# Optimization experiments

Hardware: AMD Instinct MI355X
Metric: run time of the kernel (lower is better)

Reference implementation:

```python
import jax, jax.numpy as jnp
from jax import lax

D_MODEL = 1024
BATCH = 16
SEQ = 4096
DEPTH = 4

GRID_W = 64
CTX_LEN = 256
N_MIXERS = 2
N_GLA_LAYERS = (DEPTH + 1) // 2
N_MLA_LAYERS = DEPTH // 2
EPS = 1e-6

GLA_HEADS = 4
GLA_DK = D_MODEL // 2 // GLA_HEADS
GLA_DV = D_MODEL // GLA_HEADS
GLA_GATE_RANK = 16
GLA_GATE_NORMALIZER = 16.0
GLA_CHUNK = 64
GLA_IN = 2 * GLA_HEADS * GLA_DK + 2 * GLA_HEADS * GLA_DV

MLA_HEADS = 8
MLA_NOPE = 128
MLA_ROPE = 64
MLA_QK = MLA_NOPE + MLA_ROPE
MLA_V = 128
MLA_Q_RANK = 384
MLA_KV_RANK = 256
MLA_DOWN = MLA_Q_RANK + MLA_KV_RANK + MLA_ROPE
ROPE_THETA = 10000.0
ROPE_FREQS = MLA_ROPE // 4
Q_BLOCK = 128

D_FF = 2816
CONV_W = 3


def rmsnorm(x, g):
    xf = x.astype(jnp.float32)
    y = xf * lax.rsqrt(jnp.mean(xf * xf, axis=-1, keepdims=True) + EPS)
    return (y * g.astype(jnp.float32)).astype(x.dtype)


def ada_modulation(cond, w, b):
    m = jax.nn.silu(cond) @ w + b
    return jnp.split(m, 6, axis=-1)


def modulate(x, g, shift, scale):
    return rmsnorm(x, g) * (1 + scale[..., None, :]) + shift[..., None, :]


def axial_rope_tables(length):
    rows = length // GRID_W
    t = jnp.arange(rows * GRID_W)
    row = (t // GRID_W).astype(jnp.float32)
    col = (t % GRID_W).astype(jnp.float32)
    inv = ROPE_THETA ** (-jnp.arange(ROPE_FREQS, dtype=jnp.float32) / ROPE_FREQS)
    ang = jnp.stack([row[:, None] * inv, col[:, None] * inv], axis=1)
    return jnp.cos(ang)[:, None], jnp.sin(ang)[:, None]


def apply_axial_rope(x, cos, sin):
    xr = x.astype(jnp.float32).reshape(*x.shape[:-1], 2, 2, ROPE_FREQS)
    x1, x2 = xr[..., 0, :], xr[..., 1, :]
    out = jnp.stack([x1 * cos - x2 * sin, x1 * sin + x2 * cos], axis=-2)
    return out.reshape(x.shape).astype(x.dtype)


def gla_project(h, w_in):
    B, L, _ = h.shape
    q, k, v, r = jnp.split(h @ w_in, [GLA_HEADS * GLA_DK, 2 * GLA_HEADS * GLA_DK,
                                      2 * GLA_HEADS * GLA_DK + GLA_HEADS * GLA_DV], axis=-1)
    q = q.reshape(B, L, GLA_HEADS, GLA_DK) * (GLA_DK ** -0.5)
    k = k.reshape(B, L, GLA_HEADS, GLA_DK)
    v = v.reshape(B, L, GLA_HEADS, GLA_DV)
    return q, k, v, r


def gla_log_decay(h, w1, w2, b):
    z = ((h @ w1) @ w2 + b).astype(jnp.float32)
    return (jax.nn.log_sigmoid(z) / GLA_GATE_NORMALIZER).reshape(*h.shape[:-1], GLA_HEADS, GLA_DK)


def gla_chunked(q, k, v, g, s0):
    B, L, H, _ = q.shape
    n = L // GLA_CHUNK
    def chunks(a):
        return a.reshape(B, n, GLA_CHUNK, H, a.shape[-1]).astype(jnp.float32)
    qc, kc, vc, gc = chunks(q), chunks(k), chunks(v), chunks(g)
    b = jnp.cumsum(gc, axis=2)
    b_last = b[:, :, -1:]
    q_dec = qc * jnp.exp(b)
    k_intra = kc * jnp.exp(-b)
    k_state = kc * jnp.exp(b_last - b)
    mask = jnp.tril(jnp.ones((GLA_CHUNK, GLA_CHUNK), dtype=bool))
    scores = jnp.where(mask, jnp.einsum('bnthd,bnshd->bnhts', q_dec, k_intra), 0.0)
    o_intra = jnp.einsum('bnhts,bnshv->bnthv', scores, vc)

    def step(S, xs):
        qd, ks, vv, bl = xs
        o = jnp.einsum('bthd,bhdv->bthv', qd, S)
        S = S * jnp.exp(bl)[..., None] + jnp.einsum('bthd,bthv->bhdv', ks, vv)
        return S, o

    xs = (jnp.moveaxis(q_dec, 1, 0), jnp.moveaxis(k_state, 1, 0),
          jnp.moveaxis(vc, 1, 0), jnp.moveaxis(b_last[:, :, 0], 1, 0))
    s_final, o_inter = lax.scan(step, s0.astype(jnp.float32), xs)
    o = o_intra + jnp.moveaxis(o_inter, 0, 1)
    return o.reshape(B, L, H, v.shape[-1]).astype(v.dtype), s_final


def gla_bidirectional(q, k, v, g_fwd, g_bwd, s_fwd0, s_bwd0):
    o_f, s_f = gla_chunked(q, k, v, g_fwd, s_fwd0)
    flip = lambda a: jnp.flip(a, axis=1)
    o_b, s_b = gla_chunked(flip(q), flip(k), flip(v), flip(g_bwd), s_bwd0)
    return o_f + flip(o_b), s_f, s_b


def gla_output(o, r, out_norm, w_out):
    B, L = o.shape[:2]
    o = rmsnorm(o, out_norm).reshape(B, L, GLA_HEADS * GLA_DV)
    return (o * jax.nn.silu(r)) @ w_out


def gla_mixer(h, hc, w_in, gate_w1, gate_w2, gate_b, out_norm, w_out, need_ctx_out):
    B = h.shape[0]
    s0 = jnp.zeros((B, GLA_HEADS, GLA_DK, GLA_DV), jnp.float32)
    qc, kc, vc, rc = gla_project(hc, w_in)
    gfc = gla_log_decay(hc, gate_w1[0], gate_w2[0], gate_b[0])
    gbc = gla_log_decay(hc, gate_w1[1], gate_w2[1], gate_b[1])
    oc, s_fwd, s_bwd = gla_bidirectional(qc, kc, vc, gfc, gbc, s0, s0)
    q, k, v, r = gla_project(h, w_in)
    gf = gla_log_decay(h, gate_w1[0], gate_w2[0], gate_b[0])
    gb = gla_log_decay(h, gate_w1[1], gate_w2[1], gate_b[1])
    o, _, _ = gla_bidirectional(q, k, v, gf, gb, s_fwd, s_bwd)
    out = gla_output(o, r, out_norm, w_out)
    out_c = gla_output(oc, rc, out_norm, w_out) if need_ctx_out else None
    return out, out_c


def split_norm(t, g):
    return jnp.concatenate([rmsnorm(t[..., :MLA_NOPE], g[:MLA_NOPE]),
                            rmsnorm(t[..., MLA_NOPE:], g[MLA_NOPE:])], axis=-1)


def mla_qkv(h, w_down, q_lora_norm, kv_lora_norm, w_uq, w_ukv, q_norm, k_norm, rope, want_q):
    B, L, _ = h.shape
    c_q, c_kv, k_pe = jnp.split(h @ w_down, [MLA_Q_RANK, MLA_Q_RANK + MLA_KV_RANK], axis=-1)
    kv = (rmsnorm(c_kv, kv_lora_norm) @ w_ukv).reshape(B, L, MLA_HEADS, MLA_NOPE + MLA_V)
    k_nope, v = kv[..., :MLA_NOPE], kv[..., MLA_NOPE:]
    k_nope = rmsnorm(k_nope, k_norm[:MLA_NOPE])
    k_pe = rmsnorm(k_pe, k_norm[MLA_NOPE:])[:, :, None, :]
    if rope is not None:
        k_pe = apply_axial_rope(k_pe, *rope)
    k = jnp.concatenate([k_nope, jnp.broadcast_to(k_pe, (B, L, MLA_HEADS, MLA_ROPE))], axis=-1)
    q = None
    if want_q:
        q = split_norm((rmsnorm(c_q, q_lora_norm) @ w_uq).reshape(B, L, MLA_HEADS, MLA_QK), q_norm)
        if rope is not None:
            q = jnp.concatenate([q[..., :MLA_NOPE], apply_axial_rope(q[..., MLA_NOPE:], *rope)], axis=-1)
    return q, k, v


def block_softmax_attention(q, k, v):
    B, L, H, Dh = q.shape
    nb = L // Q_BLOCK
    scale = Dh ** -0.5
    qb = jnp.moveaxis(q.reshape(B, nb, Q_BLOCK, H, Dh), 1, 0)
    def one(qblk):
        s = jnp.einsum('bqhd,bkhd->bhqk', qblk, k).astype(jnp.float32) * scale
        p = jax.nn.softmax(s, axis=-1).astype(v.dtype)
        return jnp.einsum('bhqk,bkhv->bqhv', p, v)
    o = lax.map(one, qb)
    return jnp.moveaxis(o, 0, 1).reshape(B, L, H, v.shape[-1])


def mla_mixer(h, hc, w_down, q_lora_norm, kv_lora_norm, w_uq, w_ukv, q_norm, k_norm, w_out, rope, need_ctx_out):
    B, L, _ = h.shape
    qc, kc, vc = mla_qkv(hc, w_down, q_lora_norm, kv_lora_norm, w_uq, w_ukv, q_norm, k_norm, None, need_ctx_out)
    q, k, v = mla_qkv(h, w_down, q_lora_norm, kv_lora_norm, w_uq, w_ukv, q_norm, k_norm, rope, True)
    o = block_softmax_attention(q, jnp.concatenate([kc, k], axis=1), jnp.concatenate([vc, v], axis=1))
    out = o.reshape(B, L, MLA_HEADS * MLA_V) @ w_out
    out_c = None
    if need_ctx_out:
        oc = block_softmax_attention(qc, kc, vc)
        out_c = oc.reshape(B, hc.shape[1], MLA_HEADS * MLA_V) @ w_out
    return out, out_c


def depthwise_conv3(u, w, b):
    up = jnp.pad(u, ((0, 0), (1, 1), (0, 0)))
    return up[:, :-2] * w[0] + up[:, 1:-1] * w[1] + up[:, 2:] * w[2] + b


def conv_ffn(h, w_up, conv_w, conv_b, w_down):
    u = depthwise_conv3(h @ w_up, conv_w, conv_b)
    a, g = jnp.split(u, 2, axis=-1)
    return (jax.nn.silu(g) * a) @ w_down


def setup_inputs(seed: int = 0) -> dict:
    key = jax.random.key(seed)
    ks = jax.random.split(key, 32)
    nrm = lambda k, shape, s: jax.random.normal(k, shape, jnp.float32) * s
    gain = lambda k, shape: 1.0 + 0.05 * jax.random.normal(k, shape, jnp.float32)
    return {
        'x': nrm(ks[0], (BATCH, SEQ, D_MODEL), 1.0),
        'c': nrm(ks[1], (BATCH, D_MODEL), 1.0),
        'ctx': nrm(ks[2], (BATCH, CTX_LEN, D_MODEL), 1.0),
        'c_ctx': nrm(ks[3], (D_MODEL,), 1.0),
        'w_ada': nrm(ks[4], (DEPTH, D_MODEL, 6 * D_MODEL), 0.5 * D_MODEL ** -0.5),
        'b_ada': nrm(ks[5], (DEPTH, 6 * D_MODEL), 0.02),
        'norm_mix': gain(ks[6], (DEPTH, D_MODEL)),
        'norm_ffn': gain(ks[7], (DEPTH, D_MODEL)),
        'gla_w_in': nrm(ks[8], (N_GLA_LAYERS, D_MODEL, GLA_IN), D_MODEL ** -0.5),
        'gla_gate_w1': nrm(ks[9], (N_GLA_LAYERS, 2, D_MODEL, GLA_GATE_RANK), D_MODEL ** -0.5),
        'gla_gate_w2': nrm(ks[10], (N_GLA_LAYERS, 2, GLA_GATE_RANK, GLA_HEADS * GLA_DK), GLA_GATE_RANK ** -0.5),
        'gla_gate_b': nrm(ks[11], (N_GLA_LAYERS, 2, GLA_HEADS * GLA_DK), 0.1),
        'gla_out_norm': gain(ks[12], (N_GLA_LAYERS, GLA_DV)),
        'gla_w_out': nrm(ks[13], (N_GLA_LAYERS, GLA_HEADS * GLA_DV, D_MODEL), (GLA_HEADS * GLA_DV) ** -0.5),
        'mla_w_down': nrm(ks[14], (N_MLA_LAYERS, D_MODEL, MLA_DOWN), D_MODEL ** -0.5),
        'mla_q_lora_norm': gain(ks[15], (N_MLA_LAYERS, MLA_Q_RANK)),
        'mla_kv_lora_norm': gain(ks[16], (N_MLA_LAYERS, MLA_KV_RANK)),
        'mla_w_uq': nrm(ks[17], (N_MLA_LAYERS, MLA_Q_RANK, MLA_HEADS * MLA_QK), MLA_Q_RANK ** -0.5),
        'mla_w_ukv': nrm(ks[18], (N_MLA_LAYERS, MLA_KV_RANK, MLA_HEADS * (MLA_NOPE + MLA_V)), MLA_KV_RANK ** -0.5),
        'mla_q_norm': gain(ks[19], (N_MLA_LAYERS, MLA_QK)),
        'mla_k_norm': gain(ks[20], (N_MLA_LAYERS, MLA_QK)),
        'mla_w_out': nrm(ks[21], (N_MLA_LAYERS, MLA_HEADS * MLA_V, D_MODEL), (MLA_HEADS * MLA_V) ** -0.5),
        'ffn_w_up': nrm(ks[22], (DEPTH, D_MODEL, 2 * D_FF), D_MODEL ** -0.5),
        'ffn_conv_w': nrm(ks[23], (DEPTH, CONV_W, 2 * D_FF), CONV_W ** -0.5),
        'ffn_conv_b': nrm(ks[24], (DEPTH, 2 * D_FF), 0.02),
        'ffn_w_down': nrm(ks[25], (DEPTH, D_FF, D_MODEL), D_FF ** -0.5),
    }


def reference(x, c, ctx, c_ctx, w_ada, b_ada, norm_mix, norm_ffn,
              gla_w_in, gla_gate_w1, gla_gate_w2, gla_gate_b, gla_out_norm, gla_w_out,
              mla_w_down, mla_q_lora_norm, mla_kv_lora_norm, mla_w_uq, mla_w_ukv,
              mla_q_norm, mla_k_norm, mla_w_out,
              ffn_w_up, ffn_conv_w, ffn_conv_b, ffn_w_down):
    rope = axial_rope_tables(x.shape[1])
    xc = ctx
    for i in range(DEPTH):
        last = i == DEPTH - 1
        j = i // N_MIXERS
        sh1, sc1, g1, sh2, sc2, g2 = ada_modulation(c, w_ada[i], b_ada[i])
        csh1, csc1, cg1, csh2, csc2, cg2 = ada_modulation(c_ctx, w_ada[i], b_ada[i])
# ... rest of the reference not shown
```

## Files before the change

kernel.hip:

```cpp
#include <hip/hip_runtime.h>
#include <hip/hip_cooperative_groups.h>
#include <cstdio>
#include <cstdint>
namespace cg = cooperative_groups;

#ifndef MK_MULTI
#define MK_MULTI 0
#endif

#define LAS __attribute__((address_space(3)))
#define DI __device__ __forceinline__
typedef unsigned short bf16_t;
typedef short bf16x8 __attribute__((ext_vector_type(8)));
typedef short s16x4 __attribute__((ext_vector_type(4)));
typedef float f32x2 __attribute__((ext_vector_type(2)));
typedef float f32x4 __attribute__((ext_vector_type(4)));
typedef float f32x16 __attribute__((ext_vector_type(16)));
typedef unsigned u32x2 __attribute__((ext_vector_type(2)));
typedef unsigned u32x4 __attribute__((ext_vector_type(4)));

constexpr int DM = 1024, NB = 16, SEQ = 4096, CTXL = 256;
constexpr int TL = NB * SEQ, TC = NB * CTXL, MR = TL + TC;
constexpr int KEYS = CTXL + SEQ;
constexpr int DFF = 2816, DFFH = 1408;
// ... 22 lines not shown
constexpr size_t WS_XC = WS_BAR + 16384;
constexpr size_t WS_H = WS_XC + (size_t)TC * 1024 * 4;
constexpr size_t WS_R = WS_H + (size_t)MR * 1024 * 2;
constexpr size_t WS_QK = WS_R;
constexpr size_t WS_VR = WS_QK + (size_t)MR * 1024 * 2;
constexpr size_t WS_LR = WS_VR + (size_t)MR * 2048 * 2;
constexpr int NCHI = NB * 2 * 4 * 68;
constexpr size_t WS_GQ = WS_LR + (size_t)MR * 32 * 4;
constexpr size_t WS_GK = WS_GQ + (size_t)NCHI * 64 * 128 * 2;
constexpr size_t WS_GP = WS_GK + (size_t)NCHI * 64 * 128 * 2;
constexpr size_t WS_GE = WS_GP + (size_t)NCHI * 64 * 64 * 2;
constexpr size_t WS_GLA_END = WS_GE + (size_t)NCHI * 128 * 4;
constexpr size_t WS_QRAW = WS_R;
constexpr size_t WS_DN = WS_R;
constexpr size_t WS_CQN = WS_QRAW + (size_t)MR * 1536 * 2;
constexpr size_t WS_CKVN = WS_CQN + (size_t)MR * 384 * 2;
constexpr size_t WS_KB = WS_CKVN + (size_t)MR * 256 * 2;
constexpr size_t WS_VB = WS_KB + (size_t)NB * KEYS * 1536 * 2;
constexpr size_t WS_MLA_END = WS_VB + (size_t)NB * KEYS * 1024 * 2;
constexpr size_t WS_ACT = WS_R;
constexpr size_t WS_HALO = WS_ACT + (size_t)MR * 2816 * 2;
constexpr size_t WS_XSA = WS_HALO + 272ull * 22 * 4 * 256 * 4;
constexpr size_t WS_FFN_END = WS_XSA + (size_t)MR * 1024 * 2;
constexpr size_t WS_END = WS_GLA_END > WS_MLA_END ? (WS_GLA_END > WS_FFN_END ? WS_GLA_END : WS_FFN_END) : (WS_MLA_END > WS_FFN_END ? WS_MLA_END : WS_FFN_END);
static_assert(WS_END <= (1ull << 30), "workspace over 1 GiB");

struct Params { const float* in[28]; int ph_lo, ph_hi; };

DI unsigned cvt_pk_bf16(float lo, float hi) { unsigned r; asm("v_cvt_pk_bf16_f32 %0, %1, %2" : "=v"(r) : "v"(lo), "v"(hi)); return r; }
DI float bf_lo(unsigned u) { return __uint_as_float(u << 16); }
DI float bf_hi(unsigned u) { return __uint_as_float(u & 0xffff0000u); }
DI bf16_t f2bf(float f) { return (bf16_t)(cvt_pk_bf16(f, 0.f) & 0xffffu); }
DI float wave_sum(float v) {
#pragma unroll
    for (int o = 32; o >= 1; o >>= 1) v += __shfl_xor(v, o);
    return v;
}
DI float silu_f(float v) { return v * __builtin_amdgcn_rcpf(1.0f + __expf(-v)); }
DI int crow(int r, int hi) { return (r & 3) + 8 * (r >> 2) + 4 * hi; }
DI int tid_opq() { int t = threadIdx.x; asm volatile("" : "+v"(t)); return t; }
DI int opq(int i) { asm volatile("" : "+s"(i)); return i; }

namespace pg8 {
constexpr int BM = 256, BK = 64, HALF = 128, HTB = HALF * BK * 2, STAGE_BYTES = 8 * HTB, NXCD = 8, WGM = 8;
DI int lds_byte(int r, int c) { const int st = (r >> 4) * 2 + (c >> 5), rr = r & 15, cc = c & 31, ob = rr * 64 + cc * 2; return st * 1024 + (ob ^ (((ob >> 9) & 1) << 5)); }
DI void stage_rc(int b, int& R, int& C) { const int st = b / 1024, sb = b % 1024, swz = sb ^ (((sb >> 9) & 1) << 5); R = (st >> 1) * 16 + swz / 64; C = (st & 1) * 32 + (swz % 64) / 2; }
DI int perm32(int rho) { const int n = rho >> 4, i = rho & 15; return 8 * (i >> 2) + 4 * n + (i & 3); }
struct Unit { int pm, pn; };
struct Gemm { const bf16_t* A; const bf16_t* Bt; int M, N, K, lda, ldb; };
struct StaticOrder {
    int nM, nN, nwg, G, c;
    DI void init(int M, int N, int G_, int c_) { nM = M / BM; nN = N / BM; nwg = nM * nN; G = G_; c = c_; }
    DI bool next(int i, Unit& u) const {
        const long L = (long)i * G + c; if (L >= nwg) return false;
        int wgid = (int)L; { const int q = nwg / NXCD, r = nwg % NXCD, xcd = wgid % NXCD, off = wgid / NXCD; wgid = (xcd < r ? xcd * (q + 1) : r * (q + 1) + (xcd - r) * q) + off; }
        const int nig = WGM * nN, gid = wgid / nig, fm = gid * WGM, gsz = (nM - fm) < WGM ? (nM - fm) : WGM;
        u.pm = fm + ((wgid % nig) % gsz); u.pn = (wgid % nig) / gsz; return true;
    }
};

template <class Epi, int KIND>
DI void gemm_phase(LAS unsigned char* lds, const Gemm g, const StaticOrder& S, const Epi& E) {
    constexpr bool perm = Epi::template perm_of<KIND>();
    const int tid = tid_opq(), wid = __builtin_amdgcn_readfirstlane(tid >> 6), lane = tid & 63, wr = wid >> 2, wc = wid & 3, fr = lane & 15, fq = lane >> 4;
    const int K = g.K, nt = K / BK;
    unsigned voffA[2], voffB[2];
#pragma unroll
    for (int i = 0; i < 2; ++i) { int R, C; stage_rc(tid * 16 + i * 8192, R, C); const int Rb = perm ? ((R & ~31) + perm32(R & 31)) : R;
        voffA[i] = (unsigned)(R * g.lda + C) * 2u; voffB[i] = (unsigned)(Rb * g.ldb + C) * 2u; }
// ... 612 lines not shown
                const int ocol = h * 256 + dvh * 128 + 32 * vq + l31; \
                _Pragma("unroll") for (int r = 0; r < 16; ++r) { const int t = 32 * tq + crow(r, lh); obuf[(size_t)(rowbase + sgn * t) * 1024 + ocol] = f2bf(oacc[r]); } \
            } \
            { \
                const int vq = wave & 3; \
                _Pragma("unroll") for (int j = 0; j < 2; ++j) { \
                    const int dq = 2 * (wave >> 2) + j; \
                    _Pragma("unroll") for (int r = 0; r < 16; ++r) Sacc[j][r] *= *(const LAS float*)(lds + BL + (32 * dq + crow(r, lh)) * 4); \
                    _Pragma("unroll") for (int kk = 0; kk < 4; ++kk) { \
                        const bf16x8 af = *(const LAS bf16x8*)(lds + KST + (32 * dq + l31) * 144 + (kk * 16 + 8 * lh) * 2); \
                        const bf16x8 bf = *(const LAS bf16x8*)(lds + VT + (32 * vq + l31) * 144 + (kk * 16 + 8 * lh) * 2); \
                        Sacc[j] = __builtin_amdgcn_mfma_f32_32x32x16_bf16(af, bf, Sacc[j], 0, 0, 0); } } \
            } \
            __syncthreads();     \
            { \
                const int vq = wave & 3; \
                _Pragma("unroll") for (int j = 0; j < 2; ++j) { \
                    const int dq = 2 * (wave >> 2) + j; \
                    _Pragma("unroll") for (int g = 0; g < 4; ++g) { \
                        u32x2 w; w.x = cvt_pk_bf16(Sacc[j][4 * g], Sacc[j][4 * g + 1]); w.y = cvt_pk_bf16(Sacc[j][4 * g + 2], Sacc[j][4 * g + 3]); \
                        *(LAS u32x2*)(lds + ST + (32 * vq + l31) * 272 + (32 * dq + 8 * g + 4 * lh) * 2) = w; } } \
            } } while (0)
        SCAN_LOAD(A, 0); SCAN_LOAD(B, 1);
        for (int c = 0; c < 68; c += 2) { SCAN_CHUNK(A, c); SCAN_CHUNK(B, c + 1); }
#undef SCAN_CHUNK
#undef SCAN_LOAD
    }
    __syncthreads();
}

DI void glapost_phase(const bf16_t* of, const bf16_t* ob, const bf16_t* vr, const float* onorm, bf16_t* a) {
    const int tid = tid_opq(), wave = tid >> 6, lane = tid & 63;
    const int c0 = lane * 16;
    for (int row = blockIdx.x * 8 + wave; row < MR; row += gridDim.x * 8) {
        const u32x4 f0 = *(const u32x4*)(of + (size_t)row * 1024 + c0), f1 = *(const u32x4*)(of + (size_t)row * 1024 + c0 + 8);
        const u32x4 b0 = *(const u32x4*)(ob + (size_t)row * 1024 + c0), b1 = *(const u32x4*)(ob + (size_t)row * 1024 + c0 + 8);
        const u32x4 r0 = *(const u32x4*)(vr + (size_t)row * 2048 + 1024 + c0), r1 = *(const u32x4*)(vr + (size_t)row * 2048 + 1024 + c0 + 8);
        float o[16], rr[16];
#pragma unroll
        for (int j = 0; j < 4; ++j) {
            o[2 * j] = bf_lo(f0[j]) + bf_lo(b0[j]); o[2 * j + 1] = bf_hi(f0[j]) + bf_hi(b0[j]);
            o[8 + 2 * j] = bf_lo(f1[j]) + bf_lo(b1[j]); o[8 + 2 * j + 1] = bf_hi(f1[j]) + bf_hi(b1[j]);
            rr[2 * j] = bf_lo(r0[j]); rr[2 * j + 1] = bf_hi(r0[j]); rr[8 + 2 * j] = bf_lo(r1[j]); rr[8 + 2 * j + 1] = bf_hi(r1[j]);
        }
        float ss = 0.f;
#pragma unroll
        for (int j = 0; j < 16; ++j) ss += o[j] * o[j];
        ss += __shfl_xor(ss, 1); ss += __shfl_xor(ss, 2); ss += __shfl_xor(ss, 4); ss += __shfl_xor(ss, 8);
        const float rstd = rsqrtf(ss * (1.0f / 256.0f) + 1e-6f);
        const float* gn = onorm + (c0 & 255);
        unsigned w[8];
#pragma unroll
        for (int j = 0; j < 8; ++j) {
            const float y0 = o[2 * j] * rstd * gn[2 * j] * silu_f(rr[2 * j]), y1 = o[2 * j + 1] * rstd * gn[2 * j + 1] * silu_f(rr[2 * j + 1]);
            w[j] = cvt_pk_bf16(y0, y1);
        }
        *(u32x4*)(a + (size_t)row * 1024 + c0) = (u32x4){w[0], w[1], w[2], w[3]};
        *(u32x4*)(a + (size_t)row * 1024 + c0 + 8) = (u32x4){w[4], w[5], w[6], w[7]};
    }
}

DI void rope_cs(int tpos, int lane, float& cs, float& sn) {
    const int f = lane & 15; const int pos = (lane >> 5) ? (tpos & 63) : (tpos >> 6);
    const float inv = exp2f(-(float)f * (13.287712379549449f / 16.0f));
    const float ang = (float)pos * inv;
    const float kf = rintf(ang * 0.15915494309189535f);
    float r = fmaf(-kf, 6.2831854820251465f, ang); r = fmaf(-kf, -1.7484556000744883e-7f, r);
    cs = __cosf(r); sn = __sinf(r);
}
DI float rope_apply(float y, int lane, float cs, float sn) {
    const float pr = __shfl_xor(y, 16);
    return (lane & 16) ? (pr * sn + y * cs) : (y * cs - pr * sn);
}
DI int key_of_row(int row) {
    if (row < TL) { const int b = row >> 12; return b * KEYS + CTXL + (row & 4095); }
    const int rc = row - TL; const int b = rc >> 8; return b * KEYS + (rc & 255);
}

DI void mlamid_phase(const bf16_t* dn, const float* qln, const float* kvln, const float* knorm, bf16_t* cqn, bf16_t* ckvn, bf16_t* KB) {
    const int tid = tid_opq(), wave = tid >> 6, lane = tid & 63;
    for (int row = blockIdx.x * 8 + wave; row < MR; row += gridDim.x * 8) {
        const bf16_t* src = dn + (size_t)row * 768;
        unsigned q[3]; float ss = 0.f;
#pragma unroll
        for (int i = 0; i < 3; ++i) { q[i] = *(const unsigned*)(src + i * 128 + 2 * lane); const float a = bf_lo(q[i]), b = bf_hi(q[i]); ss += a * a + b * b; }
        ss = wave_sum(ss);
        float rstd = rsqrtf(ss * (1.0f / 384.0f) + 1e-6f);
#pragma unroll
        for (int i = 0; i < 3; ++i) { const int c = i * 128 + 2 * lane; *(unsigned*)(cqn + (size_t)row * 384 + c) = cvt_pk_bf16(bf_lo(q[i]) * rstd * qln[c], bf_hi(q[i]) * rstd * qln[c + 1]); }
        const u32x2 kvv = *(const u32x2*)(src + 384 + 4 * lane);
        const float k0 = bf_lo(kvv.x), k1 = bf_hi(kvv.x), k2 = bf_lo(kvv.y), k3 = bf_hi(kvv.y);
        ss = wave_sum(k0 * k0 + k1 * k1 + k2 * k2 + k3 * k3);
        rstd = rsqrtf(ss * (1.0f / 256.0f) + 1e-6f);
        { const f32x4 g = *(const f32x4*)(kvln + 4 * lane); u32x2 w; w.x = cvt_pk_bf16(k0 * rstd * g[0], k1 * rstd * g[1]); w.y = cvt_pk_bf16(k2 * rstd * g[2], k3 * rstd * g[3]);
          *(u32x2*)(ckvn + (size_t)row * 256 + 4 * lane) = w; }
        const float x = __uint_as_float(((unsigned)src[640 + lane]) << 16);
        ss = wave_sum(x * x);
        rstd = rsqrtf(ss * (1.0f / 64.0f) + 1e-6f);
        float y = x * rstd * knorm[128 + lane];
        if (row < TL) { float cs, sn; rope_cs(row & 4095, lane, cs, sn); y = rope_apply(y, lane, cs, sn); }
        const bf16_t yb = f2bf(y);
        bf16_t* kd = KB + (size_t)key_of_row(row) * 1536 + 128 + lane;
#pragma unroll
        for (int hh = 0; hh < 8; ++hh) kd[hh * 192] = yb;
    }
}

DI void qkprep_phase(bf16_t* Q, bf16_t* KB, const float* qnorm, const float* knorm) {
    const int tid = tid_opq(), wave = tid >> 6, lane = tid & 63;
    const float qn0 = qnorm[2 * lane], qn1 = qnorm[2 * lane + 1], qnr = qnorm[128 + lane];
    const float kn0 = knorm[2 * lane], kn1 = knorm[2 * lane + 1];
    for (int row = blockIdx.x * 8 + wave; row < MR; row += gridDim.x * 8) {
        float cs = 1.f, sn = 0.f;
        const bool lat = row < TL;
        if (lat) rope_cs(row & 4095, lane, cs, sn);
        bf16_t* qr = Q + (size_t)row * 1536;
        bf16_t* kr = KB + (size_t)key_of_row(row) * 1536;
#pragma unroll
        for (int hh = 0; hh < 8; ++hh) {
            const unsigned qa = *(const unsigned*)(qr + hh * 192 + 2 * lane);
            const float xr = __uint_as_float(((unsigned)qr[hh * 192 + 128 + lane]) << 16);
            const unsigned ka = *(const unsigned*)(kr + hh * 192 + 2 * lane);
            const float a0 = bf_lo(qa), a1 = bf_hi(qa), c0 = bf_lo(ka), c1 = bf_hi(ka);
            const float s1 = wave_sum(a0 * a0 + a1 * a1), s2 = wave_sum(xr * xr), s3 = wave_sum(c0 * c0 + c1 * c1);
            const float r1 = rsqrtf(s1 * (1.0f / 128.0f) + 1e-6f), r2 = rsqrtf(s2 * (1.0f / 64.0f) + 1e-6f), r3 = rsqrtf(s3 * (1.0f / 128.0f) + 1e-6f);
            *(unsigned*)(qr + hh * 192 + 2 * lane) = cvt_pk_bf16(a0 * r1 * qn0, a1 * r1 * qn1);
            float y = xr * r2 * qnr;
            if (lat) y = rope_apply(y, lane, cs, sn);
            qr[hh * 192 + 128 + lane] = f2bf(y);
            *(unsigned*)(kr + hh * 192 + 2 * lane) = cvt_pk_bf16(c0 * r3 * kn0, c1 * r3 * kn1);
        }
    }
}

namespace att {
constexpr int DQK = 192, DV = 128, NW = 8, QBLK = 32, KVBLK = 64;
constexpr int LDQ = 1536, LDK = 1536, LDV = 1024, LDO = 1024;
constexpr float SCALE = 0.07216878364870322f;
constexpr float THR = 8.f;
constexpr size_t SHM_V = KVBLK * DV * 2, SHM_K = KVBLK * DQK * 2;
#define KSWZ(row, colB) ((row) * 384 + ((colB) ^ ((((row) >> 1) & 7) << 4)))
#define SBAR() __builtin_amdgcn_sched_barrier(0)
DI unsigned cvtpk(float lo, float hi) { unsigned r; asm volatile("v_cvt_pk_bf16_f32 %0, %1, %2" : "=v"(r) : "v"(lo), "v"(hi)); return r; }
DI void partialSM(f32x16& p0, f32x16& p1, float& m_reg, float& mn, float& alpha) {
    constexpr float C = SCALE * 1.4426950408889634f;
    float pmax = p0[0];
#pragma unroll
    for (int r = 1; r < 16; ++r) pmax = fmaxf(pmax, p0[r]);
#pragma unroll
    for (int r = 0; r < 16; ++r) pmax = fmaxf(pmax, p1[r]);
    { auto rr = __builtin_amdgcn_permlane32_swap(__float_as_uint(pmax), __float_as_uint(pmax), false, false);
      pmax = fmaxf(__uint_as_float(rr[0]), __uint_as_float(rr[1])); }
    if (__builtin_expect(__all(pmax - m_reg <= THR / SCALE), 1)) { mn = m_reg; alpha = 1.f; }
    else { mn = fmaxf(m_reg, pmax); alpha = __builtin_amdgcn_exp2f((m_reg - mn) * C); m_reg = mn; }
    const float mnC = -mn * C;
#pragma unroll
// ... 73 lines not shown
    *(bf16x8*)(K_lds + (b) * SHM_K + KSWZ(pr, pc * 2)) = kp; } while (0)
#define RESC(a) do { if (__any((a) < 1.f)) { if (hi == 0) al_l[r32] = (a); asm volatile("s_waitcnt lgkmcnt(0)" ::: "memory"); \
    _Pragma("unroll") for (int d = 0; d < 4; ++d) _Pragma("unroll") for (int r = 0; r < 16; ++r) o[d][r] *= al_l[crow(r, hi)]; } } while (0)
    f32x16 p0, p1; float mn, al; bf16x8 pa0, pa1, pa2, pa3; const int NT = seq / KVBLK;
    SLOAD(0); asm volatile("s_waitcnt vmcnt(0)" ::: "memory"); SWRITE(0); __syncthreads();
    for (int j = 0; j < NT; ++j) {
        const int cb = j & 1;
        if (j + 1 < NT) SLOAD((j + 1) * KVBLK);
        SBAR(); qkt(p0, p1, K_lds + cb * SHM_K, qr, r32, hi);
        partialSM(p0, p1, m_reg, mn, al);
        finishSM(p0, p1, al, l_reg, pa0, pa1, pa2, pa3);
        RESC(al); SBAR();
        pv_d0(o, vb0 + cb * (int)SHM_V, pa0, pa1, pa2, pa3);
        if (j + 1 < NT) { asm volatile("s_waitcnt vmcnt(0)" ::: "memory"); SWRITE(cb ^ 1); }
        __syncthreads();
    }
    if (hi == 0) li_l[r32] = l_reg; asm volatile("s_waitcnt lgkmcnt(0)" ::: "memory");
    float rli[16];
#pragma unroll
    for (int r = 0; r < 16; ++r) rli[r] = __builtin_amdgcn_rcpf(li_l[crow(r, hi)]);
    bf16_t* Ow = Ob + (long)(wid * QBLK) * LDO;
#pragma unroll
    for (int r = 0; r < 16; ++r) { const int orow = crow(r, hi);
#pragma unroll
        for (int d0 = 0; d0 < 4; ++d0) Ow[(long)orow * LDO + d0 * 32 + r32] = f2bf(o[d0][r] * rli[r]); }
#undef SLOAD
#undef SWRITE
#undef RESC
}
#undef KSWZ
#undef SBAR
}

DI void attn_phase(const bf16_t* Q, const bf16_t* KB, const bf16_t* VB, bf16_t* O, char* lds) {
    for (int it = blockIdx.x; it < 2048 + 128; it += gridDim.x) {
        int b, h, qrow0, seq;
        if (it < 2048) { b = it >> 7; h = (it >> 4) & 7; qrow0 = b * SEQ + (it & 15) * 256; seq = KEYS; }
        else { const int j = it - 2048; b = j >> 3; h = j & 7; qrow0 = TL + b * CTXL; seq = CTXL; }
        att::attn_body(Q + (size_t)qrow0 * 1536 + h * 192, KB + (size_t)b * KEYS * 1536 + h * 192, VB + (size_t)b * KEYS * 1024 + h * 128,
                       O + (size_t)qrow0 * 1024 + h * 128, seq, lds);
        __syncthreads();
    }
}

DI void fixup_phase(const float* halo, const float* cw, const float* cb, bf16_t* act) {
    const int gtid = blockIdx.x * NTHREADS + tid_opq(), gstride = gridDim.x * NTHREADS;
    for (int idx = gtid; idx < 272 * 22 * 64; idx += gstride) {
        const int c4 = (idx & 31) * 4, which = (idx >> 5) & 1, t = idx >> 6, pn = t % 22, pm = t / 22;
        const float* hp = halo + (size_t)(pm * 22 + pn) * 4 * 256;
        const bool sfirst = pm >= 256 || (pm & 15) == 0, slast = pm >= 256 || (pm & 15) == 15;
        const f32x4 z4 = (f32x4){0.f, 0.f, 0.f, 0.f};
        f32x4 pa, pg, ca, cg_, na, ng; int row;
        if (which == 0) { row = pm * 256;
            if (sfirst) { pa = z4; pg = z4; } else { const float* q = halo + (size_t)((pm - 1) * 22 + pn) * 4 * 256 + 3 * 256; pa = *(const f32x4*)(q + c4); pg = *(const f32x4*)(q + 128 + c4); }
            ca = *(const f32x4*)(hp + c4); cg_ = *(const f32x4*)(hp + 128 + c4); na = *(const f32x4*)(hp + 256 + c4); ng = *(const f32x4*)(hp + 256 + 128 + c4);
        } else { row = pm * 256 + 255;
            pa = *(const f32x4*)(hp + 2 * 256 + c4); pg = *(const f32x4*)(hp + 2 * 256 + 128 + c4); ca = *(const f32x4*)(hp + 3 * 256 + c4); cg_ = *(const f32x4*)(hp + 3 * 256 + 128 + c4);
            if (slast) { na = z4; ng = z4; } else { const float* q = halo + (size_t)((pm + 1) * 22 + pn) * 4 * 256; na = *(const f32x4*)(q + c4); ng = *(const f32x4*)(q + 128 + c4); }
        }
        const int ch = pn * 128 + c4;
        const f32x4 w0a = *(const f32x4*)(cw + ch), w1a = *(const f32x4*)(cw + 5632 + ch), w2a = *(const f32x4*)(cw + 2 * 5632 + ch), ba = *(const f32x4*)(cb + ch);
        const f32x4 w0g = *(const f32x4*)(cw + 2816 + ch), w1g = *(const f32x4*)(cw + 5632 + 2816 + ch), w2g = *(const f32x4*)(cw + 2 * 5632 + 2816 + ch), bg = *(const f32x4*)(cb + 2816 + ch);
        const f32x4 av = w0a * pa + w1a * ca + w2a * na + ba, gv = w0g * pg + w1g * cg_ + w2g * ng + bg;
        u32x2 w; w.x = cvt_pk_bf16(silu_f(gv[0]) * av[0], silu_f(gv[1]) * av[1]); w.y = cvt_pk_bf16(silu_f(gv[2]) * av[2], silu_f(gv[3]) * av[3]);
        *(u32x2*)(act + (size_t)row * 2816 + ch) = w;
    }
}

// ... 99 lines not shown
            if (rep_) grid.sync();
#else
            {
#endif
            if (op == 0) {
                norm_phase(p.in[opq(0)], p.in[opq(2)], p.in[opq(6)], modl, 0, 1024, hbuf);
                shw_phase(ws, lds);
            } else if (op == 2) {
                const int ng = (gsel == 3) ? 2 : 1;
                for (int gi = 0; gi < ng; ++gi) {
                    pg8::Gemm g; Epi E; int kind = EPI_BF16;
                    E.ldc = 0; E.xch = (LAS float*)(lds + XCH_OFF); E.q0 = nullptr; E.q1 = nullptr; E.q2 = nullptr; E.q3 = nullptr; E.q4 = nullptr; E.q5 = nullptr;
                    float* const shw_mix = (float*)(ws + WS_SHW) + (size_t)(layer * 2) * 17 * 5632; float* const shw_ffn = shw_mix + 17 * 5632;
                    float* const rs0 = (float*)(ws + WS_RS); float* const rs1 = rs0 + MR;
                    g.M = MR;
                    const int gs = gsel + gi;
                    if (gs == 0) { g.A = hbuf; g.Bt = (const bf16_t*)(ws + WS_GIN + j * SZ_GIN); g.N = 3328; g.K = 1024; g.lda = 1024; g.ldb = 1024;
                        kind = EPI_GLA_IN; E.q0 = ws + WS_QK; E.ldc = 1024; E.q1 = ws + WS_LR; E.q2 = ws + WS_VR; if (!first) { E.q3 = rs1; E.q4 = shw_mix; } }
                    else if (gs == 1 || gs == 5) { g.A = hbuf; g.Bt = (const bf16_t*)(ws + (gs == 1 ? WS_GOUT : WS_MOUT) + j * SZ_SQ); g.N = 1024; g.K = 1024; g.lda = 1024; g.ldb = 1024;
                        kind = EPI_RESID; E.ldc = 0; E.q0 = (void*)(first ? p.in[opq(0)] : xout); E.q1 = (void*)(first ? p.in[opq(2)] : xc); E.q2 = xout; E.q3 = ws; E.q4 = (void*)modl; E.q5 = (void*)(p.in[opq(7)] + layer * 1024);
                        for (int i = blockIdx.x * NTHREADS + tid_opq(); i < MR; i += gridDim.x * NTHREADS) rs1[i] = 0.f; }
                    else if (gs == 2) { g.A = hbuf; g.Bt = (const bf16_t*)(ws + WS_MDOWN + j * SZ_MDOWN); g.N = 768; g.K = 1024; g.lda = 1024; g.ldb = 1024;
                        E.q0 = ws + WS_DN; E.ldc = 768; E.q3 = rs1; E.q4 = shw_mix; }
                    else if (gs == 3) { g.A = (const bf16_t*)(ws + WS_CQN); g.Bt = (const bf16_t*)(ws + WS_MUQ + j * SZ_MUQ); g.N = 1536; g.K = 384; g.lda = 384; g.ldb = 384;
                        E.q0 = ws + WS_QRAW; E.ldc = 1536; }
                    else if (gs == 4) { g.A = (const bf16_t*)(ws + WS_CKVN); g.Bt = (const bf16_t*)(ws + WS_MUKV + j * SZ_MUKV); g.N = 2048; g.K = 256; g.lda = 256; g.ldb = 256;
                        kind = EPI_UKV; E.q0 = ws + WS_KB; E.q1 = ws + WS_VB; }
                    else if (gs == 6) { g.A = (const bf16_t*)(ws + WS_XSA); g.Bt = (const bf16_t*)(ws + WS_FUP + (size_t)layer * SZ_FUP); g.N = 5632; g.K = 1024; g.lda = 1024; g.ldb = 1024;
                        kind = EPI_FFN_UP; E.q0 = ws + WS_ACT; E.ldc = 2816; E.q1 = (void*)(p.in[opq(23)] + (size_t)layer * 3 * 2 * DFF); E.q2 = (void*)(p.in[opq(24)] + (size_t)layer * 2 * DFF);
                        E.q3 = ws + WS_HALO; E.q4 = rs0; E.q5 = shw_ffn; }
                    else { g.A = (const bf16_t*)(ws + WS_ACT); g.Bt = (const bf16_t*)(ws + WS_FDOWN + (size_t)layer * SZ_FDOWN); g.N = 1024; g.K = 2816; g.lda = 2816; g.ldb = 2816;
                        kind = EPI_RESID; E.ldc = 1; E.q0 = xout; E.q1 = xc; E.q2 = xout; E.q3 = ws; E.q4 = (void*)modl; E.q5 = layer < 3 ? (void*)(p.in[opq(6)] + (layer + 1) * 1024) : nullptr;
                        for (int i = blockIdx.x * NTHREADS + tid_opq(); i < MR; i += gridDim.x * NTHREADS) rs0[i] = 0.f; }
                    pg8::StaticOrder S; S.init(g.M, g.N, (int)gridDim.x, (int)blockIdx.x);
                    if (kind == EPI_BF16) pg8::gemm_phase<Epi, EPI_BF16>(lds, g, S, E);
                    else if (kind == EPI_GLA_IN) pg8::gemm_phase<Epi, EPI_GLA_IN>(lds, g, S, E);
                    else if (kind == EPI_RESID) pg8::gemm_phase<Epi, EPI_RESID>(lds, g, S, E);
                    else if (kind == EPI_UKV) pg8::gemm_phase<Epi, EPI_UKV>(lds, g, S, E);
                    else pg8::gemm_phase<Epi, EPI_FFN_UP>(lds, g, S, E);
                    __syncthreads();
                }
            } else if (op == 3) {
                scan_phase((const bf16_t*)(ws + WS_VR), (const bf16_t*)(ws + WS_GQ), (const bf16_t*)(ws + WS_GK), (const bf16_t*)(ws + WS_GP), (const float*)(ws + WS_GE),
                           hbuf, (bf16_t*)(ws + WS_QK), lds);
            } else if (op == 9) {
                gateprep_phase((const bf16_t*)(ws + WS_QK), (const float*)(ws + WS_LR), p.in[opq(10)] + (size_t)j * 2 * 16 * 512, p.in[opq(11)] + (size_t)j * 2 * 512,
                               (bf16_t*)(ws + WS_GQ), (bf16_t*)(ws + WS_GK), (bf16_t*)(ws + WS_GP), (float*)(ws + WS_GE), lds);
            } else if (op == 4) {
                glapost_phase(hbuf, (const bf16_t*)(ws + WS_QK), (const bf16_t*)(ws + WS_VR), p.in[opq(12)] + j * 256, hbuf);
            } else if (op == 5) {
                mlamid_phase((const bf16_t*)(ws + WS_DN), p.in[opq(15)] + j * 384, p.in[opq(16)] + j * 256, p.in[opq(20)] + j * 192, (bf16_t*)(ws + WS_CQN), (bf16_t*)(ws + WS_CKVN), (bf16_t*)(ws + WS_KB));
            } else if (op == 6) {
                qkprep_phase((bf16_t*)(ws + WS_QRAW), (bf16_t*)(ws + WS_KB), p.in[opq(19)] + j * 192, p.in[opq(20)] + j * 192);
            } else if (op == 7) {
                attn_phase((const bf16_t*)(ws + WS_QRAW), (const bf16_t*)(ws + WS_KB), (const bf16_t*)(ws + WS_VB), hbuf, (char*)smem);
            } else if (op == 8) {
                fixup_phase((const float*)(ws + WS_HALO), p.in[opq(23)] + (size_t)layer * 3 * 2 * DFF, p.in[opq(24)] + (size_t)layer * 2 * DFF, (bf16_t*)(ws + WS_ACT));
            }
            }
        }
        if (ph + 1 < p.ph_hi) { if (ph == 0) grid.sync(); else xcd_barrier(xbar); }
    }
}

extern "C" void kernel_launch(void* const* d_in, const int* in_sizes, int n_in, void* d_out, int out_size, void* d_ws, size_t ws_size, hipStream_t stream) {
    static int grid = 0;
    if (grid == 0) {
        if (n_in != 26 || ws_size < WS_END) { fprintf(stderr, "kernel_launch: n_in %d ws %zu (need %zu)\n", n_in, ws_size, (size_t)WS_END); grid = -1; return; }
        int dev = 0, cus = 0, per_cu = 0;
        hipGetDevice(&dev);
        hipDeviceGetAttribute(&cus, hipDeviceAttributeMultiprocessorCount, dev);
        if (hipFuncSetAttribute((const void*)mega, hipFuncAttributeMaxDynamicSharedMemorySize, LDS_BYTES) != hipSuccess) { fprintf(stderr, "kernel_launch: hipFuncSetAttribute failed\n"); grid = -1; return; }
        if (hipOccupancyMaxActiveBlocksPerMultiprocessor(&per_cu, (const void*)mega, NTHREADS, LDS_BYTES) != hipSuccess || per_cu < 1) { fprintf(stderr, "kernel_launch: occupancy query %d\n", per_cu); per_cu = 1; }
        (void)hipGetLastError();
        grid = cus * per_cu;
        fprintf(stderr, "kernel_launch: grid %d (cus %d x %d)\n", grid, cus, per_cu);
    }
    if (grid < 0) return;
    Params p{};
    for (int i = 0; i < 26; ++i) p.in[i] = (const float*)d_in[i];
    p.in[26] = (const float*)d_out; p.in[27] = (const float*)d_ws;
    (void)hipMemsetAsync((unsigned char*)d_ws + WS_BAR, 0, 16384, stream);
#if MK_MULTI
    for (int ph = 0; ph < NPH; ++ph) {
        p.ph_lo = ph; p.ph_hi = ph + 1;
        hipLaunchKernelGGL(mega, dim3(grid), dim3(NTHREADS), LDS_BYTES, stream, p);
    }
#else
// ... 7 lines not shown
```

Baseline: 14.41 ms.

## Skip context-row work in final layer, batch GLA-post loads, DPP wave reductions

In the last layer the context stream is unused, so the attention phase skips the context query items and several GEMMs restrict M to latent rows only. The GLA post-norm phase now processes four rows per wave and issues all their loads up front, with the norm weights hoisted out of the loop. The QK-norm prep loads all heads before computing. wave_sum is rewritten with DPP row operations plus readlane instead of shuffles. The batched loads raise register pressure, and the GEMM M restriction depends on the chosen gs indices matching the stages that only feed context outputs.

```diff
diff --git a/kernel.hip b/kernel.hip
--- a/kernel.hip
+++ b/kernel.hip
@@ -78,9 +78,13 @@
 DI float bf_hi(unsigned u) { return __uint_as_float(u & 0xffff0000u); }
 DI bf16_t f2bf(float f) { return (bf16_t)(cvt_pk_bf16(f, 0.f) & 0xffffu); }
 DI float wave_sum(float v) {
-#pragma unroll
-    for (int o = 32; o >= 1; o >>= 1) v += __shfl_xor(v, o);
-    return v;
+    v += __int_as_float(__builtin_amdgcn_update_dpp(0, __float_as_int(v), 0xB1, 0xF, 0xF, false));
+    v += __int_as_float(__builtin_amdgcn_update_dpp(0, __float_as_int(v), 0x4E, 0xF, 0xF, false));
+    v += __int_as_float(__builtin_amdgcn_update_dpp(0, __float_as_int(v), 0x141, 0xF, 0xF, false));
+    v += __int_as_float(__builtin_amdgcn_update_dpp(0, __float_as_int(v), 0x140, 0xF, 0xF, false));
+    v += __int_as_float(__builtin_amdgcn_update_dpp(0, __float_as_int(v), 0x142, 0xA, 0xF, false));
+    v += __int_as_float(__builtin_amdgcn_update_dpp(0, __float_as_int(v), 0x143, 0xC, 0xF, false));
+    return __int_as_float(__builtin_amdgcn_readlane(__float_as_int(v), 63));
 }
 DI float silu_f(float v) { return v * __builtin_amdgcn_rcpf(1.0f + __expf(-v)); }
 DI int crow(int r, int hi) { return (r & 3) + 8 * (r >> 2) + 4 * hi; }
@@ -759,31 +763,40 @@
 DI void glapost_phase(const bf16_t* of, const bf16_t* ob, const bf16_t* vr, const float* onorm, bf16_t* a) {
     const int tid = tid_opq(), wave = tid >> 6, lane = tid & 63;
     const int c0 = lane * 16;
-    for (int row = blockIdx.x * 8 + wave; row < MR; row += gridDim.x * 8) {
-        const u32x4 f0 = *(const u32x4*)(of + (size_t)row * 1024 + c0), f1 = *(const u32x4*)(of + (size_t)row * 1024 + c0 + 8);
-        const u32x4 b0 = *(const u32x4*)(ob + (size_t)row * 1024 + c0), b1 = *(const u32x4*)(ob + (size_t)row * 1024 + c0 + 8);
-        const u32x4 r0 = *(const u32x4*)(vr + (size_t)row * 2048 + 1024 + c0), r1 = *(const u32x4*)(vr + (size_t)row * 2048 + 1024 + c0 + 8);
-        float o[16], rr[16];
-#pragma unroll
-        for (int j = 0; j < 4; ++j) {
-            o[2 * j] = bf_lo(f0[j]) + bf_lo(b0[j]); o[2 * j + 1] = bf_hi(f0[j]) + bf_hi(b0[j]);
-            o[8 + 2 * j] = bf_lo(f1[j]) + bf_lo(b1[j]); o[8 + 2 * j + 1] = bf_hi(f1[j]) + bf_hi(b1[j]);
-            rr[2 * j] = bf_lo(r0[j]); rr[2 * j + 1] = bf_hi(r0[j]); rr[8 + 2 * j] = bf_lo(r1[j]); rr[8 + 2 * j + 1] = bf_hi(r1[j]);
-        }
-        float ss = 0.f;
-#pragma unroll
-        for (int j = 0; j < 16; ++j) ss += o[j] * o[j];
-        ss += __shfl_xor(ss, 1); ss += __shfl_xor(ss, 2); ss += __shfl_xor(ss, 4); ss += __shfl_xor(ss, 8);
-        const float rstd = rsqrtf(ss * (1.0f / 256.0f) + 1e-6f);
-        const float* gn = onorm + (c0 & 255);
-        unsigned w[8];
-#pragma unroll
-        for (int j = 0; j < 8; ++j) {
-            const float y0 = o[2 * j] * rstd * gn[2 * j] * silu_f(rr[2 * j]), y1 = o[2 * j + 1] * rstd * gn[2 * j + 1] * silu_f(rr[2 * j + 1]);
-            w[j] = cvt_pk_bf16(y0, y1);
-        }
-        *(u32x4*)(a + (size_t)row * 1024 + c0) = (u32x4){w[0], w[1], w[2], w[3]};
-        *(u32x4*)(a + (size_t)row * 1024 + c0 + 8) = (u32x4){w[4], w[5], w[6], w[7]};
+    float gn[16];
+#pragma unroll
+    for (int j = 0; j < 4; ++j) { const f32x4 t = *(const f32x4*)(onorm + (c0 & 255) + 4 * j); gn[4 * j] = t[0]; gn[4 * j + 1] = t[1]; gn[4 * j + 2] = t[2]; gn[4 * j + 3] = t[3]; }
+    for (int row0 = (blockIdx.x * 8 + wave) * 4; row0 < MR; row0 += gridDim.x * 32) {
+        u32x4 f0[4], f1[4], b0[4], b1[4], r0[4], r1[4];
+#pragma unroll
+        for (int q = 0; q < 4; ++q) { const size_t ro = (size_t)(row0 + q);
+            f0[q] = *(const u32x4*)(of + ro * 1024 + c0); f1[q] = *(const u32x4*)(of + ro * 1024 + c0 + 8);
+            b0[q] = *(const u32x4*)(ob + ro * 1024 + c0); b1[q] = *(const u32x4*)(ob + ro * 1024 + c0 + 8);
+            r0[q] = *(const u32x4*)(vr + ro * 2048 + 1024 + c0); r1[q] = *(const u32x4*)(vr + ro * 2048 + 1024 + c0 + 8); }
+        asm volatile("" ::: "memory");
+#pragma unroll
+        for (int q = 0; q < 4; ++q) {
+            float o[16], rr[16];
+#pragma unroll
+            for (int j = 0; j < 4; ++j) {
+                o[2 * j] = bf_lo(f0[q][j]) + bf_lo(b0[q][j]); o[2 * j + 1] = bf_hi(f0[q][j]) + bf_hi(b0[q][j]);
+                o[8 + 2 * j] = bf_lo(f1[q][j]) + bf_lo(b1[q][j]); o[8 + 2 * j + 1] = bf_hi(f1[q][j]) + bf_hi(b1[q][j]);
+                rr[2 * j] = bf_lo(r0[q][j]); rr[2 * j + 1] = bf_hi(r0[q][j]); rr[8 + 2 * j] = bf_lo(r1[q][j]); rr[8 + 2 * j + 1] = bf_hi(r1[q][j]);
+            }
+            float ss = 0.f;
+#pragma unroll
+            for (int j = 0; j < 16; ++j) ss += o[j] * o[j];
+            ss += __shfl_xor(ss, 1); ss += __shfl_xor(ss, 2); ss += __shfl_xor(ss, 4); ss += __shfl_xor(ss, 8);
+            const float rstd = rsqrtf(ss * (1.0f / 256.0f) + 1e-6f);
+            unsigned w[8];
+#pragma unroll
+            for (int j = 0; j < 8; ++j) {
+                const float y0 = o[2 * j] * rstd * gn[2 * j] * silu_f(rr[2 * j]), y1 = o[2 * j + 1] * rstd * gn[2 * j + 1] * silu_f(rr[2 * j + 1]);
+                w[j] = cvt_pk_bf16(y0, y1);
+            }
+            *(u32x4*)(a + (size_t)(row0 + q) * 1024 + c0) = (u32x4){w[0], w[1], w[2], w[3]};
+            *(u32x4*)(a + (size_t)(row0 + q) * 1024 + c0 + 8) = (u32x4){w[4], w[5], w[6], w[7]};
+        }
     }
 }
 
@@ -843,12 +856,14 @@
         if (lat) rope_cs(row & 4095, lane, cs, sn);
         bf16_t* qr = Q + (size_t)row * 1536;
         bf16_t* kr = KB + (size_t)key_of_row(row) * 1536;
+        unsigned qa[8], ka[8]; bf16_t xq[8];
+#pragma unroll
+        for (int hh = 0; hh < 8; ++hh) { qa[hh] = *(const unsigned*)(qr + hh * 192 + 2 * lane); xq[hh] = qr[hh * 192 + 128 + lane]; ka[hh] = *(const unsigned*)(kr + hh * 192 + 2 * lane); }
+        asm volatile("" ::: "memory");
 #pragma unroll
         for (int hh = 0; hh < 8; ++hh) {
-            const unsigned qa = *(const unsigned*)(qr + hh * 192 + 2 * lane);
-            const float xr = __uint_as_float(((unsigned)qr[hh * 192 + 128 + lane]) << 16);
-            const unsigned ka = *(const unsigned*)(kr + hh * 192 + 2 * lane);
-            const float a0 = bf_lo(qa), a1 = bf_hi(qa), c0 = bf_lo(ka), c1 = bf_hi(ka);
+            const float xr = __uint_as_float(((unsigned)xq[hh]) << 16);
+            const float a0 = bf_lo(qa[hh]), a1 = bf_hi(qa[hh]), c0 = bf_lo(ka[hh]), c1 = bf_hi(ka[hh]);
             const float s1 = wave_sum(a0 * a0 + a1 * a1), s2 = wave_sum(xr * xr), s3 = wave_sum(c0 * c0 + c1 * c1);
             const float r1 = rsqrtf(s1 * (1.0f / 128.0f) + 1e-6f), r2 = rsqrtf(s2 * (1.0f / 64.0f) + 1e-6f), r3 = rsqrtf(s3 * (1.0f / 128.0f) + 1e-6f);
             *(unsigned*)(qr + hh * 192 + 2 * lane) = cvt_pk_bf16(a0 * r1 * qn0, a1 * r1 * qn1);
@@ -988,8 +1003,8 @@
 #undef SBAR
 }
 
-DI void attn_phase(const bf16_t* Q, const bf16_t* KB, const bf16_t* VB, bf16_t* O, char* lds) {
-    for (int it = blockIdx.x; it < 2048 + 128; it += gridDim.x) {
+DI void attn_phase(const bf16_t* Q, const bf16_t* KB, const bf16_t* VB, bf16_t* O, char* lds, int nitems) {
+    for (int it = blockIdx.x; it < nitems; it += gridDim.x) {
         int b, h, qrow0, seq;
         if (it < 2048) { b = it >> 7; h = (it >> 4) & 7; qrow0 = b * SEQ + (it & 15) * 256; seq = KEYS; }
         else { const int j = it - 2048; b = j >> 3; h = j & 7; qrow0 = TL + b * CTXL; seq = CTXL; }
@@ -1155,6 +1170,7 @@
                     else { g.A = (const bf16_t*)(ws + WS_ACT); g.Bt = (const bf16_t*)(ws + WS_FDOWN + (size_t)layer * SZ_FDOWN); g.N = 1024; g.K = 2816; g.lda = 2816; g.ldb = 2816;
                         kind = EPI_RESID; E.ldc = 1; E.q0 = xout; E.q1 = xc; E.q2 = xout; E.q3 = ws; E.q4 = (void*)modl; E.q5 = layer < 3 ? (void*)(p.in[opq(6)] + (layer + 1) * 1024) : nullptr;
                         for (int i = blockIdx.x * NTHREADS + tid_opq(); i < MR; i += gridDim.x * NTHREADS) rs0[i] = 0.f; }
+                    if (layer == 3 && (gs == 3 || gs == 5 || gs == 6 || gs == 7)) g.M = TL;
                     pg8::StaticOrder S; S.init(g.M, g.N, (int)gridDim.x, (int)blockIdx.x);
                     if (kind == EPI_BF16) pg8::gemm_phase<Epi, EPI_BF16>(lds, g, S, E);
                     else if (kind == EPI_GLA_IN) pg8::gemm_phase<Epi, EPI_GLA_IN>(lds, g, S, E);
@@ -1176,7 +1192,7 @@
             } else if (op == 6) {
                 qkprep_phase((bf16_t*)(ws + WS_QRAW), (bf16_t*)(ws + WS_KB), p.in[opq(19)] + j * 192, p.in[opq(20)] + j * 192);
             } else if (op == 7) {
-                attn_phase((const bf16_t*)(ws + WS_QRAW), (const bf16_t*)(ws + WS_KB), (const bf16_t*)(ws + WS_VB), hbuf, (char*)smem);
+                attn_phase((const bf16_t*)(ws + WS_QRAW), (const bf16_t*)(ws + WS_KB), (const bf16_t*)(ws + WS_VB), hbuf, (char*)smem, layer == 3 ? 2048 : 2048 + 128);
             } else if (op == 8) {
                 fixup_phase((const float*)(ws + WS_HALO), p.in[opq(23)] + (size_t)layer * 3 * 2 * DFF, p.in[opq(24)] + (size_t)layer * 2 * DFF, (bf16_t*)(ws + WS_ACT));
             }
```

Result: faster. 13.95 ms (-3.2%).
